# Kernel tuning notes

Hardware: AMD Instinct MI355X
Metric: run time of the kernel (lower is better)

## Reference

```python
"""Hybrid autoregressive decoder trunk: DEPTH post-norm (DeepNorm) layers.
Each layer has two sub-layers.
1. Gated parallel token-mixing sub-layer. Three branches read the same input through one combined input projection:
   (A) dilated sliding-window causal attention with (window, dilation) head groups (128,1), (512,4) and (2048,16), plus a shared T5 relative-position bias; per-head outputs of the groups are combined weighted by their softmax denominators.
   (B) chunked causal gMLP spatial gating.
   (C) S5 complex-diagonal state-space layer followed by a GLU.
   Each branch output is projected to D_MODEL, the branches are merged by per-channel sigmoid gates computed from the input, and one output projection follows.
2. SwiGLU FFN sub-layer.
Each sub-layer ends with x <- LayerNorm(alpha * x + sublayer(x)).
Input x: (BATCH, SEQ, D_MODEL) float32. Output: (BATCH, SEQ, D_MODEL).
"""
import math
import jax
import jax.numpy as jnp
from jax import lax
import numpy as np

D_MODEL = 2048
BATCH = 8
SEQ = 4096
DEPTH = 4

ATT_PATTERNS = ((128, 1), (512, 4), (2048, 16))
N_GROUPS_A = len(ATT_PATTERNS)
HEADS_PER_GROUP = 8
HEAD_DIM = 64
N_HEADS_A = N_GROUPS_A * HEADS_PER_GROUP
QKV_WIDTH_A = N_HEADS_A * HEAD_DIM
WIDTH_A = HEADS_PER_GROUP * HEAD_DIM
ATT_BLOCK = 128
N_REL_BUCKETS = 32
REL_MAX_DIST = 2048
NEG_INF = -1e30
CHUNK = 128
WIDTH_B = 768
N_GROUPS_B = 6
GROUP_B = WIDTH_B // N_GROUPS_B
WIDTH_C = 768
SSM_GROUP = 16
N_GROUPS_C = WIDTH_C // SSM_GROUP
SSM_STATE = 64
DT_MIN = 1e-3
DT_MAX = 1e-1
N_BRANCH = 3
D_FF = -(-8 * D_MODEL // (3 * 256)) * 256
ALPHA = (2 * DEPTH) ** 0.25
BETA = (8 * DEPTH) ** -0.25
IN_SPLIT = (QKV_WIDTH_A, QKV_WIDTH_A, QKV_WIDTH_A, 2 * WIDTH_B, WIDTH_C, N_BRANCH * D_MODEL)
IN_COLS = sum(IN_SPLIT)


def _layer_norm(x, g, b, eps=1e-5):
    xf = x.astype(jnp.float32)
    mu = jnp.mean(xf, axis=-1, keepdims=True)
    var = jnp.mean(jnp.square(xf - mu), axis=-1, keepdims=True)
    return ((xf - mu) * lax.rsqrt(var + eps) * g + b).astype(x.dtype)


def _t5_bucket(dist):
    max_exact = N_REL_BUCKETS // 2
    d = np.maximum(dist, 1).astype(np.float32)
    scale = (N_REL_BUCKETS - max_exact) / math.log(REL_MAX_DIST / max_exact)
    large = max_exact + (np.log(d / max_exact) * scale).astype(np.int32)
    large = np.minimum(large, N_REL_BUCKETS - 1)
    return np.where(dist < max_exact, dist, large).astype(np.int32)


def _band_steps():
    i = np.arange(ATT_BLOCK)[:, None]
    kk = np.arange(2 * ATT_BLOCK)[None, :]
    return ATT_BLOCK + i - kk


def _group_rel_bias(rel_bias, g, dilation):
    bucket = _t5_bucket(np.maximum(_band_steps(), 0) * dilation)
    cols = rel_bias[:, g * HEADS_PER_GROUP:(g + 1) * HEADS_PER_GROUP]
    return jnp.transpose(cols[bucket], (2, 0, 1)).astype(jnp.float32)


def _dilated_window_attention(q, k, v, bias, dilation, n_steps):
    '''Causal attention of position t over t - dilation*j, j = 0..n_steps.
    q, k, v: (B, S, H, hd). Returns o (B, S, H, hd) float32 and log-denominator (B, S, H).'''
    bsz, s, h, hd = q.shape
    L = s // dilation
    nb = -(-L // ATT_BLOCK)
    lp = nb * ATT_BLOCK

    def to_streams(t):
        t = t.reshape(bsz, L, dilation, h, hd).transpose(0, 2, 1, 3, 4)
        return jnp.pad(t, ((0, 0), (0, 0), (0, lp - L), (0, 0), (0, 0)))

    def to_band(t):
        t = jnp.pad(t, ((0, 0), (0, 0), (ATT_BLOCK, 0), (0, 0), (0, 0)))
        t = t.reshape(bsz, dilation, nb + 1, ATT_BLOCK, h, hd)
        return jnp.concatenate([t[:, :, :-1], t[:, :, 1:]], axis=3)

    qb = to_streams(q).reshape(bsz, dilation, nb, ATT_BLOCK, h, hd)
    kb = to_band(to_streams(k))
    vb = to_band(to_streams(v))
    steps = _band_steps()
    key_idx = (np.arange(nb)[:, None] - 1) * ATT_BLOCK + np.arange(2 * ATT_BLOCK)[None, :]
    mask = ((steps >= 0) & (steps <= n_steps))[None, None] & (key_idx >= 0)[:, None, None, :]
    logits = jnp.einsum('brnqhd,brnkhd->brnhqk', qb, kb, preferred_element_type=jnp.float32)
    logits = jnp.where(mask, logits * (hd ** -0.5) + bias, NEG_INF)
    m = jnp.max(logits, axis=-1, keepdims=True)
    p = jnp.exp(logits - m)
    den = jnp.sum(p, axis=-1, keepdims=True)
    o = jnp.einsum('brnhqk,brnkhd->brnqhd', p, vb.astype(jnp.float32)) / jnp.swapaxes(den, 3, 4)
    lse = jnp.swapaxes((m + jnp.log(den))[..., 0], 3, 4)
    o = o.reshape(bsz, dilation, lp, h, hd)[:, :, :L].transpose(0, 2, 1, 3, 4).reshape(bsz, s, h, hd)
    lse = lse.reshape(bsz, dilation, lp, h)[:, :, :L].transpose(0, 2, 1, 3).reshape(bsz, s, h)
    return o, lse


def _spatial_gating(z, ln_g, ln_b, w_s, b_s):
    '''z: (B, S, 2*WIDTH_B) after GELU. Returns u * (W_s LN(v) + b) within causal 128-chunks.'''
    bsz, s, _ = z.shape
    u, v = jnp.split(z, 2, axis=-1)
    v = _layer_norm(v, ln_g, ln_b)
    vc = v.reshape(bsz, s // CHUNK, CHUNK, N_GROUPS_B, GROUP_B)
    w = jnp.tril(w_s)
    mixed = jnp.einsum('gts,bnsgc->bntgc', w, vc) + jnp.transpose(b_s)[:, :, None]
    return u * mixed.reshape(bsz, s, WIDTH_B)


def _ssm_combine(e1, e2):
    a1r, a1i, b1r, b1i = e1
    a2r, a2i, b2r, b2i = e2
    return (a2r * a1r - a2i * a1i,
            a2r * a1i + a2i * a1r,
            a2r * b1r - a2i * b1i + b2r,
            a2r * b1i + a2i * b1r + b2i)


def _s5(u, lam_re, lam_im, log_dt, b_re, b_im, c_re, c_im, d_skip):
    '''u: (B, S, WIDTH_C). Per group g: x_t = Abar x_{t-1} + Bbar u_t; y_t = Re(C x_t) + D u_t.'''
    bsz, s, _ = u.shape
    f32 = jnp.float32
    uf = u.astype(f32)
    ug = uf.reshape(bsz, s, N_GROUPS_C, SSM_GROUP)
    lr = lam_re.astype(f32)
    li = lam_im.astype(f32)
    dt = jnp.exp(log_dt.astype(f32))[:, None]
    mag = jnp.exp(lr * dt)
    ab_re = mag * jnp.cos(li * dt)
    ab_im = mag * jnp.sin(li * dt)
    nrm = lr * lr + li * li
    cr = ((ab_re - 1.0) * lr + ab_im * li) / nrm
    ci = (ab_im * lr - (ab_re - 1.0) * li) / nrm
    bb_re = cr[..., None] * b_re - ci[..., None] * b_im
    bb_im = cr[..., None] * b_im + ci[..., None] * b_re
    bu_re = jnp.einsum('bsgh,gph->bsgp', ug, bb_re.astype(f32))
    bu_im = jnp.einsum('bsgh,gph->bsgp', ug, bb_im.astype(f32))
    a_re = jnp.broadcast_to(ab_re[None, None], (1, s, N_GROUPS_C, SSM_STATE))
    a_im = jnp.broadcast_to(ab_im[None, None], (1, s, N_GROUPS_C, SSM_STATE))
    _, _, xr, xi = lax.associative_scan(_ssm_combine, (a_re, a_im, bu_re, bu_im), axis=1)
    y = (jnp.einsum('bsgp,ghp->bsgh', xr, c_re.astype(f32))
         - jnp.einsum('bsgp,ghp->bsgh', xi, c_im.astype(f32)))
    return y.reshape(bsz, s, WIDTH_C) + d_skip.astype(f32) * uf


def setup_inputs(seed: int = 0) -> dict:
    key = jax.random.key(seed)
    ks = iter(jax.random.split(key, 32))
    nrm = lambda shape, scale: jax.random.normal(next(ks), shape, jnp.float32) * scale
    gain = lambda shape: 1.0 + nrm(shape, 0.02)
    n_idx = jnp.arange(SSM_STATE, dtype=jnp.float32)
    return {
        'x': nrm((BATCH, SEQ, D_MODEL), 1.0),
        'w_in': nrm((DEPTH, D_MODEL, IN_COLS), D_MODEL ** -0.5),
        'b_in': nrm((DEPTH, IN_COLS), 0.02),
        'rel_bias': nrm((N_REL_BUCKETS, N_HEADS_A), 0.1),
        'sgu_ln_g': gain((DEPTH, WIDTH_B)),
        'sgu_ln_b': nrm((DEPTH, WIDTH_B), 0.02),
        'w_s': nrm((DEPTH, N_GROUPS_B, CHUNK, CHUNK), CHUNK ** -0.5),
        'b_s': gain((DEPTH, N_GROUPS_B, CHUNK)),
        'lam_re': -0.5 + nrm((DEPTH, N_GROUPS_C, SSM_STATE), 0.01),
        'lam_im': math.pi * n_idx + nrm((DEPTH, N_GROUPS_C, SSM_STATE), 0.01),
        'log_dt': jax.random.uniform(next(ks), (DEPTH, N_GROUPS_C), jnp.float32,
                                     minval=math.log(DT_MIN), maxval=math.log(DT_MAX)),
        'b_re': nrm((DEPTH, N_GROUPS_C, SSM_STATE, SSM_GROUP), (2 * SSM_GROUP) ** -0.5),
        'b_im': nrm((DEPTH, N_GROUPS_C, SSM_STATE, SSM_GROUP), (2 * SSM_GROUP) ** -0.5),
        'c_re': nrm((DEPTH, N_GROUPS_C, SSM_GROUP, SSM_STATE), SSM_STATE ** -0.5),
        'c_im': nrm((DEPTH, N_GROUPS_C, SSM_GROUP, SSM_STATE), SSM_STATE ** -0.5),
        'd_skip': nrm((DEPTH, WIDTH_C), 1.0),
        'w_glu': nrm((DEPTH, WIDTH_C, WIDTH_C), WIDTH_C ** -0.5),
        'b_glu': nrm((DEPTH, WIDTH_C), 0.02),
        'w_pa': nrm((DEPTH, WIDTH_A, D_MODEL), WIDTH_A ** -0.5),
        'w_pb': nrm((DEPTH, WIDTH_B, D_MODEL), WIDTH_B ** -0.5),
        'w_pc': nrm((DEPTH, WIDTH_C, D_MODEL), WIDTH_C ** -0.5),
        'w_o': nrm((DEPTH, D_MODEL, D_MODEL), BETA * D_MODEL ** -0.5),
        'ln1_g': gain((DEPTH, D_MODEL)),
        'ln1_b': nrm((DEPTH, D_MODEL), 0.02),
        'w_ffn_in': nrm((DEPTH, D_MODEL, 2 * D_FF), D_MODEL ** -0.5),
        'w_ffn_out': nrm((DEPTH, D_FF, D_MODEL), BETA * D_FF ** -0.5),
        'ln2_g': gain((DEPTH, D_MODEL)),
        'ln2_b': nrm((DEPTH, D_MODEL), 0.02),
    }


def reference(x, w_in, b_in, rel_bias, sgu_ln_g, sgu_ln_b, w_s, b_s, lam_re, lam_im, log_dt,
              b_re, b_im, c_re, c_im, d_skip, w_glu, b_glu, w_pa, w_pb, w_pc, w_o,
              ln1_g, ln1_b, w_ffn_in, w_ffn_out, ln2_g, ln2_b):
    dt = x.dtype
    bsz, s, _ = x.shape
    offs = np.cumsum(IN_SPLIT)[:-1].tolist()
    group_bias = [_group_rel_bias(rel_bias, g, dil) for g, (_, dil) in enumerate(ATT_PATTERNS)]
    for l in range(DEPTH):
        proj = x @ w_in[l] + b_in[l]
        q, k, v, zb, uc, gl = jnp.split(proj, offs, axis=-1)
        q = q.reshape(bsz, s, N_HEADS_A, HEAD_DIM)
        k = k.reshape(bsz, s, N_HEADS_A, HEAD_DIM)
        v = v.reshape(bsz, s, N_HEADS_A, HEAD_DIM)
        outs, lses = [], []
        for g, (window, dil) in enumerate(ATT_PATTERNS):
            sl = slice(g * HEADS_PER_GROUP, (g + 1) * HEADS_PER_GROUP)
            o_g, lse_g = _dilated_window_attention(q[:, :, sl], k[:, :, sl], v[:, :, sl],
                                                   group_bias[g], dil, window // dil)
            outs.append(o_g)
            lses.append(lse_g)
        wts = jax.nn.softmax(jnp.stack(lses, axis=0), axis=0)
        ya = jnp.sum(wts[..., None] * jnp.stack(outs, axis=0), axis=0)
        ya = ya.reshape(bsz, s, WIDTH_A).astype(dt)
        yb = _spatial_gating(jax.nn.gelu(zb), sgu_ln_g[l], sgu_ln_b[l], w_s[l], b_s[l]).astype(dt)
        yc = jax.nn.gelu(_s5(uc, lam_re[l], lam_im[l], log_dt[l], b_re[l], b_im[l],
                             c_re[l], c_im[l], d_skip[l]))
        yc = (yc * jax.nn.sigmoid(yc @ w_glu[l] + b_glu[l])).astype(dt)
        gates = jax.nn.sigmoid(gl.reshape(bsz, s, N_BRANCH, D_MODEL))
        merged = (gates[:, :, 0] * (ya @ w_pa[l]) + gates[:, :, 1] * (yb @ w_pb[l])
                  + gates[:, :, 2] * (yc @ w_pc[l]))
        x = _layer_norm(ALPHA * x + merged @ w_o[l], ln1_g[l], ln1_b[l]).astype(dt)
        gate_f, up = jnp.split(x @ w_ffn_in[l], 2, axis=-1)
        f = (jax.nn.silu(gate_f) * up) @ w_ffn_out[l]
        x = _layer_norm(ALPHA * x + f, ln2_g[l], ln2_b[l]).astype(dt)
    return x
```

## Files before the change

kernel.hip:

```cpp
#include <hip/hip_runtime.h>
#include <cstdio>
#include <cstdint>

#ifndef MK_MULTI
#define MK_MULTI 0
#endif

#ifndef MK_REPEAT
#define MK_REPEAT (-1)
#endif
#define REP(tag) for (int rep_ = 0; rep_ < ((MK_REPEAT) == (tag) ? 2 : 1); ++rep_)
#define GAS __attribute__((address_space(1)))
#define LAS __attribute__((address_space(3)))
typedef unsigned short bf16_t;
typedef short bf16x8 __attribute__((ext_vector_type(8)));
typedef float f32x4 __attribute__((ext_vector_type(4)));
typedef float f32x2 __attribute__((ext_vector_type(2)));
typedef float f32x16 __attribute__((ext_vector_type(16)));
typedef unsigned u32x4 __attribute__((ext_vector_type(4)));
typedef unsigned u32x2 __attribute__((ext_vector_type(2)));

constexpr int DM = 2048, BATCH = 8, SEQ = 4096, DEPTH = 4, MTOK = BATCH * SEQ;
constexpr int NCOLS_IN = 13056, DFF = 5632;
constexpr float ALPHA = 1.681792830507429f;
// ... 272 lines not shown
    float* out; unsigned char* ws;
    int ph_lo, ph_hi;
};
enum { I_X = 0, I_WIN, I_BIN, I_REL, I_SLNG, I_SLNB, I_WS, I_BS, I_LRE, I_LIM, I_LDT, I_BRE, I_BIM, I_CRE, I_CIM, I_DSK, I_WGLU, I_BGLU, I_WPA, I_WPB, I_WPC, I_WO,
       I_LN1G, I_LN1B, I_WFF1, I_WFF2, I_LN2G, I_LN2B };

typedef const __attribute__((address_space(4))) unsigned char* kptr_t;
#define KIN(kp, i)  ((const float*)(const GAS float*)(*(const float* const __attribute__((address_space(4)))*)((kp) + 8 * (i))))
#define KOUT(kp)    ((float*)(GAS float*)(*(float* const __attribute__((address_space(4)))*)((kp) + 224)))
#define KWS(kp)     ((unsigned char*)(GAS unsigned char*)(*(unsigned char* const __attribute__((address_space(4)))*)((kp) + 232)))
static_assert(sizeof(Args) == 248, "Args layout");

#define EPI_ROWS_BEGIN  _Pragma("unroll") for (int ai = 0; ai < 2; ++ai) _Pragma("unroll") for (int m = 0; m < 4; ++m) { const int rl = ai * 128 + wr * 64 + m * 16 + fr;
#define EPI_ROWS_END    asm volatile("" ::: "memory"); }
#define EPI_LOADV(v, ai, bj, m) float v[8]; { const f32x4 a0 = acc[ai][bj][m][0], a1 = acc[ai][bj][m][1]; v[0] = a0[0]; v[1] = a0[1]; v[2] = a0[2]; v[3] = a0[3]; v[4] = a1[0]; v[5] = a1[1]; v[6] = a1[2]; v[7] = a1[3]; }

struct EpiInProj {
    static constexpr bool PERM = true;
    bf16_t *Q, *Kb, *U, *UC, *G; const float* bias;
    template <int MODE> __device__ __forceinline__ void run(const f32x4 (&acc)[2][2][4][2], bf16_t* base, int ld, int row0, int colt, int bcol0, int wr, int wc, int fr, int fq) const {
        f32x4 bv[2][2];
#pragma unroll
        for (int bj = 0; bj < 2; ++bj)
#pragma unroll
            for (int n = 0; n < 2; ++n) bv[bj][n] = *(const f32x4*)(bias + bcol0 + bj * 128 + 4 * n);
        EPI_ROWS_BEGIN
            bf16_t* rowp = base + (size_t)(row0 + rl) * ld + colt + wc * 32 + 8 * fq;
#pragma unroll
            for (int bj = 0; bj < 2; ++bj) { EPI_LOADV(v, ai, bj, m)
#pragma unroll
                for (int j = 0; j < 8; ++j) { float x = v[j] + bv[bj][j >> 2][j & 3];
                    if (MODE == 0) x *= 0.125f * LOG2E; else if (MODE == 2) x = gelu_tanh(x); else if (MODE == 3) x = fast_sigmoid(x);
                    v[j] = x; }
                *(u32x4*)(rowp + bj * 128) = pack8(v); }
        EPI_ROWS_END
    }
    __device__ __forceinline__ void operator()(const f32x4 (&acc)[2][2][4][2], const Unit& u, int wr, int wc, int fr, int fq) const {
        const int pn = u.pn, row0 = u.pm * 256, bcol0 = pn * 256 + wc * 32 + 8 * fq;
        if (pn < 6) run<0>(acc, Q, 1536, row0, pn * 256, bcol0, wr, wc, fr, fq);
        else if (pn < 12) run<1>(acc, Kb, 1536, row0, (pn - 6) * 256, bcol0, wr, wc, fr, fq);
        else if (pn < 15) run<2>(acc, U, 768, row0, (pn - 12) * 256, bcol0, wr, wc, fr, fq);
        else if (pn < 18) {
            f32x4 bv[2][2];
#pragma unroll
            for (int bj = 0; bj < 2; ++bj)
#pragma unroll
                for (int n = 0; n < 2; ++n) bv[bj][n] = *(const f32x4*)(bias + bcol0 + bj * 128 + 4 * n);
            EPI_ROWS_BEGIN
#pragma unroll
                for (int bj = 0; bj < 2; ++bj) { EPI_LOADV(v, ai, bj, m)
#pragma unroll
                    for (int j = 0; j < 8; ++j) v[j] += bv[bj][j >> 2][j & 3];
                    const int cc = (pn - 15) * 256 + bj * 128 + wc * 32 + 8 * fq;
                    *(u32x4*)(UC + ((size_t)(cc >> 4) * MTOK + row0 + rl) * 16 + (cc & 15)) = pack8(v); }
            EPI_ROWS_END
        }
        else run<3>(acc, G, 6144, row0, (pn - 18) * 256, bcol0, wr, wc, fr, fq);
    }
};
struct EpiSwap {
    static constexpr bool PERM = true;
    bf16_t *VT, *VGT; const float* bias; int nvt;
    __device__ __forceinline__ void operator()(const f32x4 (&acc)[2][2][4][2], const Unit& u, int wr, int wc, int fr, int fq) const {
        const bool isv = u.pm < nvt;
        bf16_t* base = isv ? VT + (size_t)u.pm * 256 * MTOK : VGT + (size_t)(u.pm - nvt) * 256 * MTOK;
        const int col0 = u.pn * 256 + wc * 32 + 8 * fq;
        EPI_ROWS_BEGIN
// ... 37 lines not shown
            for (int bj = 0; bj < 2; ++bj) { EPI_LOADV(v, ai, bj, m)
                const int col = u.pn * 256 + bj * 128 + wc * 32 + 8 * fq, h0 = col & 15;
                const size_t off = (size_t)g * MTOK * 16 + (size_t)(n0 + rl) * 1024 + col;
                float yi[8], uu[8]; unpack8(*(const u32x4*)(YI + off), yi); unpack8(*(const u32x4*)(UC + off), uu);
                const f32x4 d0 = *(const f32x4*)(dsk + g * 16 + h0), d1 = *(const f32x4*)(dsk + g * 16 + h0 + 4);
#pragma unroll
                for (int j = 0; j < 8; ++j) v[j] = gelu_tanh(v[j] + yi[j] + (j < 4 ? d0[j & 3] : d1[j & 3]) * uu[j]);
                *(u32x4*)(YC + off) = pack8(v); }
        EPI_ROWS_END
    }
};
struct EpiGlu {
    static constexpr bool PERM = true;
    const bf16_t* YC; const float* bias; bf16_t* YC2;
    __device__ __forceinline__ void operator()(const f32x4 (&acc)[2][2][4][2], const Unit& u, int wr, int wc, int fr, int fq) const {
        const int col0 = u.pn * 256 + wc * 32 + 8 * fq;
        EPI_ROWS_BEGIN
#pragma unroll
            for (int bj = 0; bj < 2; ++bj) { EPI_LOADV(v, ai, bj, m)
                const int col = col0 + bj * 128; const size_t off = (size_t)(u.pm * 256 + rl) * 768 + col;
                float y[8]; unpack8(*(const u32x4*)(YC + ((size_t)(col >> 4) * MTOK + (size_t)(u.pm * 256 + rl)) * 16 + (col & 15)), y);
                const f32x4 b0 = *(const f32x4*)(bias + col), b1 = *(const f32x4*)(bias + col + 4);
#pragma unroll
                for (int j = 0; j < 8; ++j) v[j] = y[j] * fast_sigmoid(v[j] + (j < 4 ? b0[j & 3] : b1[j & 3]));
                *(u32x4*)(YC2 + off) = pack8(v); }
        EPI_ROWS_END
    }
};
template <bool ACCUM> struct EpiMerge {
    static constexpr bool PERM = true;
    const bf16_t* G; bf16_t* O;
    __device__ __forceinline__ void operator()(const f32x4 (&acc)[2][2][4][2], const Unit& u, int wr, int wc, int fr, int fq) const {
        const int col0 = u.pn * 256 + wc * 32 + 8 * fq;
        EPI_ROWS_BEGIN
#pragma unroll
            for (int bj = 0; bj < 2; ++bj) { EPI_LOADV(v, ai, bj, m)
                const int col = col0 + bj * 128; const size_t r = (size_t)(u.pm * 256 + rl);
                float gt[8]; unpack8(*(const u32x4*)(G + r * 6144 + col), gt);
                bf16_t* op = O + r * 2048 + col;
                if (ACCUM) { float pv[8]; unpack8(*(const u32x4*)op, pv);
#pragma unroll
                    for (int j = 0; j < 8; ++j) v[j] = pv[j] + gt[j] * v[j]; }
                else {
#pragma unroll
                    for (int j = 0; j < 8; ++j) v[j] = gt[j] * v[j]; }
                *(u32x4*)op = pack8(v); }
        EPI_ROWS_END
    }
};
template <bool LN> struct EpiResid {
    static constexpr bool PERM = false;
    const float* xres; float* out; const f32x2* stat; const float* lng; const float* lnb;
    __device__ __forceinline__ void operator()(const f32x4 (&acc)[2][2][4][2], const Unit& u, int wr, int wc, int fr, int fq) const {
        const int col0 = u.pn * 256 + wc * 32 + 4 * fq;
        f32x4 gv[2][2], bv[2][2];
        if (LN) {
#pragma unroll
            for (int bj = 0; bj < 2; ++bj)
#pragma unroll
                for (int n = 0; n < 2; ++n) { gv[bj][n] = *(const f32x4*)(lng + col0 + bj * 128 + n * 16); bv[bj][n] = *(const f32x4*)(lnb + col0 + bj * 128 + n * 16); }
        }
        EPI_ROWS_BEGIN
            const size_t row = (size_t)(u.pm * 256 + rl), off = row * DM + col0;
            f32x2 st = {0.f, 1.f}; if (LN) st = stat[row];
#pragma unroll
            for (int bj = 0; bj < 2; ++bj)
#pragma unroll
                for (int n = 0; n < 2; ++n) { f32x4 xr = *(const f32x4*)(xres + off + bj * 128 + n * 16);
                    if (LN) xr = (xr - st.x) * st.y * gv[bj][n] + bv[bj][n];
                    *(f32x4*)(out + off + bj * 128 + n * 16) = xr * ALPHA + acc[ai][bj][m][n]; }
        EPI_ROWS_END
    }
};
struct EpiSwiglu {
    static constexpr bool PERM = true;
    bf16_t* H;
    __device__ __forceinline__ void operator()(const f32x4 (&acc)[2][2][4][2], const Unit& u, int wr, int wc, int fr, int fq) const {
        const int col0 = u.pn * 128 + wc * 32 + 8 * fq;
        EPI_ROWS_BEGIN
            { EPI_LOADV(gv, ai, 0, m) EPI_LOADV(uv, ai, 1, m)
#pragma unroll
              for (int j = 0; j < 8; ++j) gv[j] = silu(gv[j]) * uv[j];
              *(u32x4*)(H + (size_t)(u.pm * 256 + rl) * DFF + col0) = pack8(gv); }
        EPI_ROWS_END
    }
};

struct Frame {
    LAS unsigned char* lds;
    int tid, lane, wave, vcu, G;
};

__device__ __forceinline__ void transpose_item(const float* W, int K, int N, bf16_t* WT, int k0, int n0s, int n0d, LAS float* scr, int lane) {
    float wv[32];
#pragma unroll
    for (int i = 0; i < 32; ++i) wv[i] = W[(size_t)(k0 + 2 * i + (lane >> 5)) * N + n0s + (lane & 31)];
#pragma unroll
    for (int i = 0; i < 32; ++i) scr[(2 * i + (lane >> 5)) * 33 + (lane & 31)] = wv[i];
    asm volatile("s_waitcnt lgkmcnt(0)" ::: "memory");
    const int c = lane & 7;
#pragma unroll
    for (int j = 0; j < 4; ++j) { const int n = (lane >> 3) + 8 * j; const LAS float* s = scr + (8 * c) * 33 + n;
        u32x4 o; o.x = cvt_pk_bf16(s[0 * 33], s[1 * 33]); o.y = cvt_pk_bf16(s[2 * 33], s[3 * 33]); o.z = cvt_pk_bf16(s[4 * 33], s[5 * 33]); o.w = cvt_pk_bf16(s[6 * 33], s[7 * 33]);
        *(u32x4*)(WT + (size_t)(n0d + n) * K + k0 + 8 * c) = o; }
    asm volatile("s_waitcnt lgkmcnt(0)" ::: "memory");
}
__device__ __forceinline__ int inproj_src_col(int d) {
    if (d < 3072) return d;
    if (d < 3840) return 4608 + (d - 3072);
    if (d < 4608) return 6144 + (d - 3840);
    if (d < 10752) return 6912 + (d - 4608);
    if (d < 11264) return 3072 + (d - 10752);
    if (d < 12032) return 5376 + (d - 11264);
    return 3072 + 512 + (d - 12032);
}
__device__ __forceinline__ int ff1_src_col(int d) { const int pn = d >> 8, w = d & 255; return (w < 128) ? (128 * pn + w) : (DFF + 128 * pn + (w - 128)); }
// ... 132 lines not shown
    const int lane = F.lane, q = lane & 31, hh = lane >> 5, w = F.wave;
    u32x4 kr[6], vr[6];
#define ATT_DECODE(u_) const int g = (u_) >> 10, r_ = (u_) & 1023, b = r_ >> 7, r2_ = r_ & 127, h = r2_ >> 4, blk8 = r2_ & 15; \
        const int dil = (g == 0) ? 1 : (g == 1 ? 4 : 16), Ls = SEQ / dil, nb8 = Ls / 256; const int c = blk8 / nb8, M0 = (blk8 % nb8) * 256, gh = g * 8 + h;
#define ATT_FETCH(u_) do { ATT_DECODE(u_) \
        _Pragma("unroll") for (int i = 0; i < 6; ++i) { const int idx = F.tid + 512 * i, row = idx >> 3, ch = idx & 7; int pos = M0 - 128 + row; pos = pos < 0 ? 0 : pos; \
            kr[i] = *(const u32x4*)(Kb + ((size_t)b * SEQ + (size_t)pos * dil + c) * 1536 + gh * 64 + ch * 8); } \
        _Pragma("unroll") for (int i = 0; i < 6; ++i) { const int idx = F.tid + 512 * i, dim = idx / 48, ch = idx % 48; int pos = M0 - 128 + ch * 8; pos = pos < 0 ? 0 : pos; \
            vr[i] = *(const u32x4*)(VT + (size_t)(gh * 64 + dim) * MTOK + (size_t)b * SEQ + (size_t)c * Ls + pos); } } while (0)
    if (F.vcu < 3072) ATT_FETCH(F.vcu);
    for (int u = F.vcu; u < 3072; u += F.G) {
        ATT_DECODE(u)
        const size_t tq = (size_t)b * SEQ + (size_t)(M0 + 32 * w + q) * dil + c;
        bf16_t* qrow = Qb + tq * 1536 + gh * 64;
        bf16x8 qf[4];
#pragma unroll
        for (int s = 0; s < 4; ++s) qf[s] = *(const bf16x8*)(qrow + s * 16 + hh * 8);
#pragma unroll
        for (int i = 0; i < 6; ++i) { const int idx = F.tid + 512 * i, row = idx >> 3, ch = idx & 7; *(LAS u32x4*)(lk + row * ATT_KROW + ch * 16) = kr[i]; }
#pragma unroll
        for (int i = 0; i < 6; ++i) { const int idx = F.tid + 512 * i, dim = idx / 48, ch = idx % 48; LAS unsigned char* d = lv + dim * ATT_VROW + ch * 16;
            *(LAS u32x2*)d = (u32x2){vr[i].x, vr[i].y}; *(LAS u32x2*)(d + 8) = (u32x2){vr[i].z, vr[i].w}; }
        if (u + F.G < 3072) ATT_FETCH(u + F.G);
        __syncthreads();
        const int jmin = (M0 == 0 && w < 4) ? 4 - w : 0;
        const LAS float* tb = tab + gh * 192;
        f32x16 sc[5];
        float mx = -3.0e38f;
#pragma unroll
        for (int j = 0; j < 5; ++j) {
            const LAS unsigned char* krow = lk + (32 * w + 32 * j + q) * ATT_KROW + hh * 16;
            f32x16 acc;
#pragma unroll
            for (int i = 0; i < 16; ++i) acc[i] = 0.f;
#pragma unroll
            for (int s = 0; s < 4; ++s) { const bf16x8 kf = *(const LAS bf16x8*)(krow + s * 32); acc = __builtin_amdgcn_mfma_f32_32x32x16_bf16(kf, qf[s], acc, 0, 0, 0); }
            const float tmask = (j < jmin) ? -1.0e30f : 0.f;
#pragma unroll
            for (int i = 0; i < 16; ++i) { const int ki = (i & 3) + 8 * (i >> 2) + 4 * hh; const float v = acc[i] + tb[159 + q - 32 * j - ki] + tmask; acc[i] = v; mx = fmaxf(mx, v); }
            sc[j] = acc;
        }
        mx = fmaxf(mx, shfl_xor_l(mx, 32, lane));
        float den = 0.f;
        f32x16 o0, o1;
#pragma unroll
        for (int i = 0; i < 16; ++i) { o0[i] = 0.f; o1[i] = 0.f; }
#pragma unroll
        for (int j = 0; j < 5; ++j) {
            float p[16];
#pragma unroll
            for (int i = 0; i < 16; ++i) { p[i] = __builtin_amdgcn_exp2f(sc[j][i] - mx); den += p[i]; }
#pragma unroll
            for (int s = 0; s < 2; ++s) {
                union { bf16x8 v; unsigned w4[4]; } pf;
#pragma unroll
                for (int e = 0; e < 4; ++e) pf.w4[e] = cvt_pk_bf16(p[8 * s + 2 * e], p[8 * s + 2 * e + 1]);
#pragma unroll
                for (int d = 0; d < 2; ++d) {
                    const LAS unsigned char* vrow = lv + (d * 32 + q) * ATT_VROW + (32 * w + 32 * j + 16 * s + 4 * hh) * 2;
                    union { bf16x8 v; u32x2 h2[2]; } vf;
                    vf.h2[0] = *(const LAS u32x2*)vrow; vf.h2[1] = *(const LAS u32x2*)(vrow + 16);
                    if (d == 0) o0 = __builtin_amdgcn_mfma_f32_32x32x16_bf16(vf.v, pf.v, o0, 0, 0, 0);
                    else        o1 = __builtin_amdgcn_mfma_f32_32x32x16_bf16(vf.v, pf.v, o1, 0, 0, 0);
                }
            }
        }
        den += shfl_xor_l(den, 32, lane);
        const float rden = 1.0f / den;
        bf16_t* orow = dry ? (bf16_t*)(ws + WS_YC) + tq * 1536 + gh * 64 : qrow;
#pragma unroll
        for (int d = 0; d < 2; ++d)
#pragma unroll
// ... 70 lines not shown
    const int gt = F.vcu * 512 + F.tid, NGT = F.G * 512;
    const f32x2* PW = (const f32x2*)(ws + WS_TAB + (size_t)l * TAB_LAYER + TAB_PW);
    const float* E = (const float*)(ws + WS_E); bf16_t* XIN = (bf16_t*)(ws + WS_XIN);
    for (int i = gt; i < BATCH * 48 * 64; i += NGT) {
        const int p = i & 63, g = (i >> 6) % 48, b = (i >> 6) / 48;
        const f32x2 aT = PW[(size_t)(g * 64 + p) * 65 + 64];
        float xr = 0.f, xi = 0.f;
        for (int c = 0; c < 64; ++c) {
            const int n = b * 64 + c;
            bf16_t* xo = XIN + ((size_t)g * 512 + n) * 256;
            xo[p] = (bf16_t)(cvt_pk_bf16(xr, 0.f) & 0xffffu); xo[64 + p] = (bf16_t)(cvt_pk_bf16(xi, 0.f) & 0xffffu); xo[128 + p] = 0; xo[192 + p] = 0;
            const float er = E[((size_t)n * 48 + g) * 128 + p], ei = E[((size_t)n * 48 + g) * 128 + 64 + p];
            const float nr = aT.x * xr - aT.y * xi + er, ni = aT.x * xi + aT.y * xr + ei; xr = nr; xi = ni;
        }
    }
    const bf16_t* O = (const bf16_t*)(ws + WS_Q); const float* LSE = (const float*)(ws + WS_LSE); bf16_t* YA = (bf16_t*)(ws + WS_YA);
    for (size_t i = gt; i < (size_t)MTOK * 64; i += NGT) {
        const size_t tok = i >> 6; const int h = (int)(i >> 3) & 7, ch = (int)i & 7;
        const float l0 = LSE[tok * 24 + h], l1 = LSE[tok * 24 + 8 + h], l2 = LSE[tok * 24 + 16 + h];
        const float mx = fmaxf(l0, fmaxf(l1, l2));
        float w0 = __builtin_amdgcn_exp2f((l0 - mx) * LOG2E), w1 = __builtin_amdgcn_exp2f((l1 - mx) * LOG2E), w2 = __builtin_amdgcn_exp2f((l2 - mx) * LOG2E);
        const float rs = 1.0f / (w0 + w1 + w2); w0 *= rs; w1 *= rs; w2 *= rs;
        float o0[8], o1[8], o2[8];
        unpack8(*(const u32x4*)(O + tok * 1536 + h * 64 + ch * 8), o0); unpack8(*(const u32x4*)(O + tok * 1536 + 512 + h * 64 + ch * 8), o1); unpack8(*(const u32x4*)(O + tok * 1536 + 1024 + h * 64 + ch * 8), o2);
#pragma unroll
        for (int j = 0; j < 8; ++j) o0[j] = w0 * o0[j] + w1 * o1[j] + w2 * o2[j];
        *(u32x4*)(YA + tok * 512 + h * 64 + ch * 8) = pack8(o0);
    }
}

__device__ __forceinline__ void phase_ln(const Frame& F, kptr_t kp, const float* gam, const float* bet, bool final_out) {
    const int gw = F.vcu * NWAVES + F.wave, NGW = F.G * NWAVES;
    bf16_t* XB = (bf16_t*)(KWS(kp) + WS_XB); f32x2* STAT = (f32x2*)(KWS(kp) + WS_STAT);
    for (int r = gw; r < MTOK; r += NGW) {
        f32x4* xr = (f32x4*)(KOUT(kp) + (size_t)r * DM) + F.lane;
        f32x4 v[8]; float s = 0.f;
#pragma unroll
        for (int j = 0; j < 8; ++j) { v[j] = xr[64 * j]; s += (v[j][0] + v[j][1]) + (v[j][2] + v[j][3]); }
        const float mean = wave_sum(s, F.lane) * (1.0f / DM); float s2 = 0.f;
#pragma unroll
        for (int j = 0; j < 8; ++j) { v[j] = v[j] - mean; s2 += (v[j][0] * v[j][0] + v[j][1] * v[j][1]) + (v[j][2] * v[j][2] + v[j][3] * v[j][3]); }
        const float rstd = 1.0f / sqrtf(wave_sum(s2, F.lane) * (1.0f / DM) + LN_EPS);
        if (F.lane == 0) STAT[r] = (f32x2){mean, rstd};
        u32x2* ob = (u32x2*)(XB + (size_t)r * DM) + F.lane;
#pragma unroll
        for (int j = 0; j < 8; ++j) { const f32x4 gg = *((const f32x4*)gam + F.lane + 64 * j), bb = *((const f32x4*)bet + F.lane + 64 * j);
            const f32x4 o = v[j] * rstd * gg + bb;
            if (final_out) xr[64 * j] = o;
            else { u32x2 w; w.x = cvt_pk_bf16(o[0], o[1]); w.y = cvt_pk_bf16(o[2], o[3]); ob[64 * j] = w; } }
    }
}

__global__ void __launch_bounds__(NWAVES * 64, 2) mk_fwd(Args args) {
    extern __shared__ __attribute__((aligned(16))) unsigned char lds_raw[];
    LAS unsigned char* const lds = (LAS unsigned char*)lds_raw;
    int wave_s = __builtin_amdgcn_readfirstlane((int)threadIdx.x >> 6); asm volatile("" : "+s"(wave_s));
    for (int u = threadIdx.x; u < (LDS_BYTES - LDSCTL_OFF) / 4; u += NWAVES * 64) ((LAS unsigned*)(lds + LDSCTL_OFF))[u] = 0u;
    __syncthreads();
#if MK_MULTI
#define GRID_BAR() do {} while (0)
#else
    (void)xcd_barrier_post((unsigned*)(args.ws + WS_CTL) + CW_BAR, (volatile LAS unsigned*)(lds + MISC_OFF) + 8);
#define GRID_BAR() do { PH_REFRESH(); unsigned* bp_ = (unsigned*)(ws + WS_CTL) + CW_BAR; asm volatile("" : "+s"(bp_)); XcdBarrier b_; b_.bar = bp_; b_.x = xb_xcc_id(); b_.st = (volatile LAS unsigned*)(lds + MISC_OFF) + 8; xcd_barrier(b_, F.tid == 0); } while (0)
#endif
    const int lo = args.ph_lo, hi = args.ph_hi;
#define IN(k) (lo <= (k) && (k) < hi)
#define SEAM(k) do { if (IN((k) + 1)) GRID_BAR(); } while (0)
    LAS unsigned char* const ring = lds + RING_OFF;

#define PH_BEGIN() kptr_t kp = (kptr_t)__builtin_amdgcn_kernarg_segment_ptr(); asm volatile("" : "+s"(kp)); unsigned char* ws = KWS(kp); \
        int bx = (int)blockIdx.x; asm volatile("" : "+s"(bx)); unsigned wz_ = (unsigned)wave_s << 6; asm volatile("" : "+s"(wz_)); int tid_ = (int)__builtin_amdgcn_mbcnt_hi(~0u, __builtin_amdgcn_mbcnt_lo(~0u, wz_)); int G_ = (int)gridDim.x; asm volatile("" : "+s"(G_)); \
        Frame F; F.lds = lds; F.tid = tid_; F.lane = tid_ & 63; F.wave = wave_s; F.G = G_; F.vcu = (G_ % 8 == 0) ? (bx % 8) * (G_ / 8) + bx / 8 : bx;
#define PH_REFRESH() do { unsigned wz2_ = (unsigned)wave_s << 6; asm volatile("" : "+s"(wz2_)); F.tid = (int)__builtin_amdgcn_mbcnt_hi(~0u, __builtin_amdgcn_mbcnt_lo(~0u, wz2_)); F.lane = F.tid & 63; } while (0)
    if (IN(0)) { PH_BEGIN(); phase_tables(F, kp); SEAM(0); }
    if (IN(1)) { PH_BEGIN(); REP(1) phase_kj(F, kp); SEAM(1); }
    for (int l = 0; l < DEPTH; ++l) {
        const int pb = 2 + l * NPH;
        if (IN(pb + 0)) { PH_BEGIN(); REP(0) phase_convert(F, kp, l); REP(2) phase_s5mats(F, kp, l); SEAM(pb + 0); }
        if (IN(pb + 1)) { PH_BEGIN(); REP(3) {
            const float* biasr = (const float*)(ws + WS_MISC + MS_BIASR);
            { pg8::DenseSched S; S.init(ws + WS_XB, ws + WS_WIN, MTOK, 10752, DM, F.G, bx);
              EpiInProj E{(bf16_t*)(ws + WS_Q), (bf16_t*)(ws + WS_K), (bf16_t*)(ws + WS_U), (bf16_t*)(ws + WS_UC), (bf16_t*)(ws + WS_GATES), biasr};
// ... 28 lines not shown
            phase_attention(F, kp, false);
            SEAM(pb + 2);
        }
        if (IN(pb + 3)) { PH_BEGIN(); REP(5) phase_carry_combine(F, kp, l); SEAM(pb + 3); }
        if (IN(pb + 4)) { PH_BEGIN(); REP(6) { PH_REFRESH();
            pg8::GroupSched S; S.nM = 2; S.nN = 4; S.nwg = 384; S.G = F.G; S.c = bx; S.toep = 0;
            S.A = (const char*)(ws + WS_XIN); S.gA = (size_t)512 * 256 * 2; S.tA = (size_t)256 * 256 * 2;
            S.B = (const char*)(ws + WS_S5QM); S.gB = (size_t)1024 * 256 * 2; S.tB = (size_t)256 * 256 * 2;
            EpiS5B E{(const bf16_t*)(ws + WS_YI), (const bf16_t*)(ws + WS_UC), KIN(kp, I_DSK) + l * 768, (bf16_t*)(ws + WS_YC)};
            pg8::gemm_phase(F.tid, ring, 256, pg8::dense_op(256), pg8::dense_op(256), S, E); }
            SEAM(pb + 4);
        }
        if (IN(pb + 5)) { PH_BEGIN(); REP(7) { PH_REFRESH();
            pg8::DenseSched S; S.init(ws + WS_YC, ws + WS_WGLU, MTOK, 768, 768, F.G, bx); S.tA = (size_t)256 * 32;
            pg8::OpDesc dA; dA.rs = 32u; dA.ks = 4u * (unsigned)MTOK * 32u; dA.cshift = 4; dA.cstride = (unsigned)MTOK * 32u;
            EpiGlu E{(const bf16_t*)(ws + WS_YC), KIN(kp, I_BGLU) + l * 768, (bf16_t*)(ws + WS_YC2)};
            pg8::gemm_phase(F.tid, ring, 768, dA, pg8::dense_op(768), S, E); }
            SEAM(pb + 5);
        }
        if (IN(pb + 6)) { PH_BEGIN();
            { pg8::DenseSched S; S.init(ws + WS_YA, ws + WS_WPA, MTOK, DM, 512, F.G, bx);
              EpiMerge<false> E{(const bf16_t*)(ws + WS_GATES), (bf16_t*)(ws + WS_MERGED)};
              pg8::gemm_phase(F.tid, ring, 512, pg8::dense_op(512), pg8::dense_op(512), S, E); }
            PH_REFRESH();
            { pg8::DenseSched S; S.init(ws + WS_YB, ws + WS_WPB, MTOK, DM, 768, F.G, bx);
              EpiMerge<true> E{(const bf16_t*)(ws + WS_GATES) + 2048, (bf16_t*)(ws + WS_MERGED)};
              pg8::gemm_phase(F.tid, ring, 768, pg8::dense_op(768), pg8::dense_op(768), S, E); }
            PH_REFRESH();
            { pg8::DenseSched S; S.init(ws + WS_YC2, ws + WS_WPC, MTOK, DM, 768, F.G, bx);
              EpiMerge<true> E{(const bf16_t*)(ws + WS_GATES) + 4096, (bf16_t*)(ws + WS_MERGED)};
              pg8::gemm_phase(F.tid, ring, 768, pg8::dense_op(768), pg8::dense_op(768), S, E); }
            SEAM(pb + 6);
        }
        if (IN(pb + 7)) { PH_BEGIN();
            pg8::DenseSched S; S.init(ws + WS_MERGED, ws + WS_WO, MTOK, DM, DM, F.G, bx);
            const f32x2* stat = (const f32x2*)(ws + WS_STAT);
            if (l == 0) { EpiResid<false> E{KIN(kp, I_X), KOUT(kp), stat, nullptr, nullptr};
                pg8::gemm_phase(F.tid, ring, DM, pg8::dense_op(DM), pg8::dense_op(DM), S, E); }
            else { EpiResid<true> E{(const float*)KOUT(kp), KOUT(kp), stat, KIN(kp, I_LN2G) + (l - 1) * DM, KIN(kp, I_LN2B) + (l - 1) * DM};
                pg8::gemm_phase(F.tid, ring, DM, pg8::dense_op(DM), pg8::dense_op(DM), S, E); }
            SEAM(pb + 7);
        }
        if (IN(pb + 8)) { PH_BEGIN(); phase_ln(F, kp, KIN(kp, I_LN1G) + l * DM, KIN(kp, I_LN1B) + l * DM, false); SEAM(pb + 8); }
        if (IN(pb + 9)) { PH_BEGIN();
            pg8::DenseSched S; S.init(ws + WS_XB, ws + WS_WFF1, MTOK, 2 * DFF, DM, F.G, bx);
            EpiSwiglu E{(bf16_t*)(ws + WS_H)};
            pg8::gemm_phase(F.tid, ring, DM, pg8::dense_op(DM), pg8::dense_op(DM), S, E);
#if MK_REPEAT == 11
            PH_REFRESH(); asm volatile("" : "+s"(bx)); S.init(ws + WS_XB, ws + WS_WFF1, MTOK, 2 * DFF, DM, F.G, bx);
            pg8::gemm_phase(F.tid, ring, DM, pg8::dense_op(DM), pg8::dense_op(DM), S, E);
#endif
            SEAM(pb + 9);
        }
        if (IN(pb + 10)) { PH_BEGIN();
            pg8::DenseSched S; S.init(ws + WS_H, ws + WS_WFF2, MTOK, DM, DFF, F.G, bx);
            EpiResid<true> E{(const float*)KOUT(kp), KOUT(kp), (const f32x2*)(ws + WS_STAT), KIN(kp, I_LN1G) + l * DM, KIN(kp, I_LN1B) + l * DM};
            pg8::gemm_phase(F.tid, ring, DFF, pg8::dense_op(DFF), pg8::dense_op(DFF), S, E);
            SEAM(pb + 10);
        }
        if (IN(pb + 11)) { PH_BEGIN(); phase_ln(F, kp, KIN(kp, I_LN2G) + l * DM, KIN(kp, I_LN2B) + l * DM, l + 1 == DEPTH); SEAM(pb + 11); }
    }
#undef IN
#undef SEAM
}

extern "C" void kernel_launch(void* const* d_in, const int* in_sizes, int n_in, void* d_out, int out_size, void* d_ws, size_t ws_size, hipStream_t stream) {
    static int grid = 0;
    if (grid == 0) {
        if (n_in != 28 || out_size != MTOK * DM || ws_size < WS_END) { fprintf(stderr, "kernel_launch: unexpected problem (n_in %d, out %d, ws %zu, need %zu)\n", n_in, out_size, ws_size, (size_t)WS_END); grid = -1; return; }
        int dev = 0, cus = 0, per_cu = 0;
        if (hipGetDevice(&dev) != hipSuccess || hipDeviceGetAttribute(&cus, hipDeviceAttributeMultiprocessorCount, dev) != hipSuccess) { grid = -1; return; }
        if (hipFuncSetAttribute((const void*)mk_fwd, hipFuncAttributeMaxDynamicSharedMemorySize, LDS_BYTES) != hipSuccess) { fprintf(stderr, "kernel_launch: hipFuncSetAttribute failed\n"); grid = -1; return; }
        if (hipOccupancyMaxActiveBlocksPerMultiprocessor(&per_cu, (const void*)mk_fwd, NWAVES * 64, LDS_BYTES) != hipSuccess || per_cu < 1) { fprintf(stderr, "kernel_launch: occupancy query says %d\n", per_cu); }
        (void)hipGetLastError();
        grid = cus;
    }
    if (grid < 0) return;
    (void)hipMemsetAsync((char*)d_ws + WS_CTL, 0, CTL_ZERO_BYTES, stream);
    Args a{};
    for (int i = 0; i < 28; ++i) a.in[i] = (const float*)d_in[i];
    a.out = (float*)d_out; a.ws = (unsigned char*)d_ws;
#if MK_MULTI
    for (int p = 0; p < 2 + DEPTH * NPH; ++p) { a.ph_lo = p; a.ph_hi = p + 1; hipLaunchKernelGGL(mk_fwd, dim3(grid), dim3(NWAVES * 64), LDS_BYTES, stream, a); }
#else
    a.ph_lo = 0; a.ph_hi = 2 + DEPTH * NPH;
    hipLaunchKernelGGL(mk_fwd, dim3(grid), dim3(NWAVES * 64), LDS_BYTES, stream, a);
#endif
    const hipError_t le = hipPeekAtLastError();
    if (le != hipSuccess) fprintf(stderr, "kernel_launch: launch failed: %s\n", hipGetErrorName(le));
}
```

Measured before the change: 18.58 ms.

## Emit bf16 residual copy in GEMM epilogue, LN reads bf16, batch epilogue loads

The residual epilogue now also writes a bf16 copy of the pre-norm sum, so the LayerNorm phase reads bf16 rows instead of fp32 to compute its stats and normalized output. Merge and residual epilogues are restructured to issue all global loads before compute, exposing more memory-level parallelism. Some epilogue stores become nontemporal, and attention seeds the MFMA accumulator with the bias and mask instead of adding them afterward. LN statistics now come from bf16-rounded values, which slightly changes numerics. Extra epilogue writes are added, and timing-repeat probe blocks are reorganized.

```diff
diff --git a/kernel.hip b/kernel.hip
--- a/kernel.hip
+++ b/kernel.hip
@@ -328,7 +328,7 @@
                 for (int j = 0; j < 8; ++j) { float x = v[j] + bv[bj][j >> 2][j & 3];
                     if (MODE == 0) x *= 0.125f * LOG2E; else if (MODE == 2) x = gelu_tanh(x); else if (MODE == 3) x = fast_sigmoid(x);
                     v[j] = x; }
-                *(u32x4*)(rowp + bj * 128) = pack8(v); }
+                __builtin_nontemporal_store(pack8(v), (u32x4*)(rowp + bj * 128)); }
         EPI_ROWS_END
     }
     __device__ __forceinline__ void operator()(const f32x4 (&acc)[2][2][4][2], const Unit& u, int wr, int wc, int fr, int fq) const {
@@ -432,25 +432,34 @@
     const bf16_t* G; bf16_t* O;
     __device__ __forceinline__ void operator()(const f32x4 (&acc)[2][2][4][2], const Unit& u, int wr, int wc, int fr, int fq) const {
         const int col0 = u.pn * 256 + wc * 32 + 8 * fq;
-        EPI_ROWS_BEGIN
-#pragma unroll
-            for (int bj = 0; bj < 2; ++bj) { EPI_LOADV(v, ai, bj, m)
-                const int col = col0 + bj * 128; const size_t r = (size_t)(u.pm * 256 + rl);
-                float gt[8]; unpack8(*(const u32x4*)(G + r * 6144 + col), gt);
-                bf16_t* op = O + r * 2048 + col;
-                if (ACCUM) { float pv[8]; unpack8(*(const u32x4*)op, pv);
-#pragma unroll
-                    for (int j = 0; j < 8; ++j) v[j] = pv[j] + gt[j] * v[j]; }
-                else {
-#pragma unroll
-                    for (int j = 0; j < 8; ++j) v[j] = gt[j] * v[j]; }
-                *(u32x4*)op = pack8(v); }
-        EPI_ROWS_END
+#pragma unroll
+        for (int ai = 0; ai < 2; ++ai) {
+            u32x4 gw[4][2], pw[4][2];
+#pragma unroll
+            for (int m = 0; m < 4; ++m)
+#pragma unroll
+                for (int bj = 0; bj < 2; ++bj) { const size_t r = (size_t)(u.pm * 256 + ai * 128 + wr * 64 + m * 16 + fr); const int col = col0 + bj * 128;
+                    gw[m][bj] = *(const u32x4*)(G + r * 6144 + col); if (ACCUM) pw[m][bj] = *(const u32x4*)(O + r * 2048 + col); }
+#pragma unroll
+            for (int m = 0; m < 4; ++m)
+#pragma unroll
+                for (int bj = 0; bj < 2; ++bj) { const size_t r = (size_t)(u.pm * 256 + ai * 128 + wr * 64 + m * 16 + fr); const int col = col0 + bj * 128;
+                    EPI_LOADV(v, ai, bj, m)
+                    float gt[8]; unpack8(gw[m][bj], gt);
+                    if (ACCUM) { float pv[8]; unpack8(pw[m][bj], pv);
+#pragma unroll
+                        for (int j = 0; j < 8; ++j) v[j] = pv[j] + gt[j] * v[j]; }
+                    else {
+#pragma unroll
+                        for (int j = 0; j < 8; ++j) v[j] = gt[j] * v[j]; }
+                    *(u32x4*)(O + r * 2048 + col) = pack8(v); }
+            asm volatile("" ::: "memory");
+        }
     }
 };
 template <bool LN> struct EpiResid {
     static constexpr bool PERM = false;
-    const float* xres; float* out; const f32x2* stat; const float* lng; const float* lnb;
+    const float* xres; float* out; const f32x2* stat; const float* lng; const float* lnb; bf16_t* yb;
     __device__ __forceinline__ void operator()(const f32x4 (&acc)[2][2][4][2], const Unit& u, int wr, int wc, int fr, int fq) const {
         const int col0 = u.pn * 256 + wc * 32 + 4 * fq;
         f32x4 gv[2][2], bv[2][2];
@@ -460,16 +469,29 @@
 #pragma unroll
                 for (int n = 0; n < 2; ++n) { gv[bj][n] = *(const f32x4*)(lng + col0 + bj * 128 + n * 16); bv[bj][n] = *(const f32x4*)(lnb + col0 + bj * 128 + n * 16); }
         }
-        EPI_ROWS_BEGIN
-            const size_t row = (size_t)(u.pm * 256 + rl), off = row * DM + col0;
-            f32x2 st = {0.f, 1.f}; if (LN) st = stat[row];
-#pragma unroll
-            for (int bj = 0; bj < 2; ++bj)
-#pragma unroll
-                for (int n = 0; n < 2; ++n) { f32x4 xr = *(const f32x4*)(xres + off + bj * 128 + n * 16);
-                    if (LN) xr = (xr - st.x) * st.y * gv[bj][n] + bv[bj][n];
-                    *(f32x4*)(out + off + bj * 128 + n * 16) = xr * ALPHA + acc[ai][bj][m][n]; }
-        EPI_ROWS_END
+#pragma unroll
+        for (int h2 = 0; h2 < 4; ++h2) {
+            const int ai = h2 >> 1, m0 = (h2 & 1) * 2;
+            f32x4 xr[2][2][2]; f32x2 st[2];
+#pragma unroll
+            for (int mm = 0; mm < 2; ++mm) { const size_t row = (size_t)(u.pm * 256 + ai * 128 + wr * 64 + (m0 + mm) * 16 + fr), off = row * DM + col0;
+                st[mm] = (f32x2){0.f, 1.f}; if (LN) st[mm] = stat[row];
+#pragma unroll
+                for (int bj = 0; bj < 2; ++bj)
+#pragma unroll
+                    for (int n = 0; n < 2; ++n) xr[mm][bj][n] = *(const f32x4*)(xres + off + bj * 128 + n * 16); }
+#pragma unroll
+            for (int mm = 0; mm < 2; ++mm) { const size_t row = (size_t)(u.pm * 256 + ai * 128 + wr * 64 + (m0 + mm) * 16 + fr), off = row * DM + col0;
+#pragma unroll
+                for (int bj = 0; bj < 2; ++bj)
+#pragma unroll
+                    for (int n = 0; n < 2; ++n) { f32x4 x = xr[mm][bj][n];
+                        if (LN) x = (x - st[mm].x) * st[mm].y * gv[bj][n] + bv[bj][n];
+                        const f32x4 y = x * ALPHA + acc[ai][bj][m0 + mm][n];
+                        *(f32x4*)(out + off + bj * 128 + n * 16) = y;
+                        u32x2 w; w.x = cvt_pk_bf16(y[0], y[1]); w.y = cvt_pk_bf16(y[2], y[3]); *(u32x2*)(yb + off + bj * 128 + n * 16) = w; } }
+            asm volatile("" ::: "memory");
+        }
     }
 };
 struct EpiSwiglu {
@@ -481,7 +503,7 @@
             { EPI_LOADV(gv, ai, 0, m) EPI_LOADV(uv, ai, 1, m)
 #pragma unroll
               for (int j = 0; j < 8; ++j) gv[j] = silu(gv[j]) * uv[j];
-              *(u32x4*)(H + (size_t)(u.pm * 256 + rl) * DFF + col0) = pack8(gv); }
+              __builtin_nontemporal_store(pack8(gv), (u32x4*)(H + (size_t)(u.pm * 256 + rl) * DFF + col0)); }
         EPI_ROWS_END
     }
 };
@@ -680,12 +702,14 @@
             const LAS unsigned char* krow = lk + (32 * w + 32 * j + q) * ATT_KROW + hh * 16;
             f32x16 acc;
 #pragma unroll
-            for (int i = 0; i < 16; ++i) acc[i] = 0.f;
+            for (int i = 0; i < 16; ++i) { const int ki = (i & 3) + 8 * (i >> 2) + 4 * hh; acc[i] = tb[159 + q - 32 * j - ki]; }
+            if (j < jmin) {
+#pragma unroll
+                for (int i = 0; i < 16; ++i) acc[i] = -1.0e30f; }
 #pragma unroll
             for (int s = 0; s < 4; ++s) { const bf16x8 kf = *(const LAS bf16x8*)(krow + s * 32); acc = __builtin_amdgcn_mfma_f32_32x32x16_bf16(kf, qf[s], acc, 0, 0, 0); }
-            const float tmask = (j < jmin) ? -1.0e30f : 0.f;
-#pragma unroll
-            for (int i = 0; i < 16; ++i) { const int ki = (i & 3) + 8 * (i >> 2) + 4 * hh; const float v = acc[i] + tb[159 + q - 32 * j - ki] + tmask; acc[i] = v; mx = fmaxf(mx, v); }
+#pragma unroll
+            for (int i = 0; i < 16; ++i) mx = fmaxf(mx, acc[i]);
             sc[j] = acc;
         }
         mx = fmaxf(mx, shfl_xor_l(mx, 32, lane));
@@ -822,22 +846,40 @@
 __device__ __forceinline__ void phase_ln(const Frame& F, kptr_t kp, const float* gam, const float* bet, bool final_out) {
     const int gw = F.vcu * NWAVES + F.wave, NGW = F.G * NWAVES;
     bf16_t* XB = (bf16_t*)(KWS(kp) + WS_XB); f32x2* STAT = (f32x2*)(KWS(kp) + WS_STAT);
-    for (int r = gw; r < MTOK; r += NGW) {
-        f32x4* xr = (f32x4*)(KOUT(kp) + (size_t)r * DM) + F.lane;
-        f32x4 v[8]; float s = 0.f;
-#pragma unroll
-        for (int j = 0; j < 8; ++j) { v[j] = xr[64 * j]; s += (v[j][0] + v[j][1]) + (v[j][2] + v[j][3]); }
-        const float mean = wave_sum(s, F.lane) * (1.0f / DM); float s2 = 0.f;
-#pragma unroll
-        for (int j = 0; j < 8; ++j) { v[j] = v[j] - mean; s2 += (v[j][0] * v[j][0] + v[j][1] * v[j][1]) + (v[j][2] * v[j][2] + v[j][3] * v[j][3]); }
-        const float rstd = 1.0f / sqrtf(wave_sum(s2, F.lane) * (1.0f / DM) + LN_EPS);
-        if (F.lane == 0) STAT[r] = (f32x2){mean, rstd};
-        u32x2* ob = (u32x2*)(XB + (size_t)r * DM) + F.lane;
-#pragma unroll
-        for (int j = 0; j < 8; ++j) { const f32x4 gg = *((const f32x4*)gam + F.lane + 64 * j), bb = *((const f32x4*)bet + F.lane + 64 * j);
-            const f32x4 o = v[j] * rstd * gg + bb;
-            if (final_out) xr[64 * j] = o;
-            else { u32x2 w; w.x = cvt_pk_bf16(o[0], o[1]); w.y = cvt_pk_bf16(o[2], o[3]); ob[64 * j] = w; } }
+    if (final_out) {
+        for (int r = gw; r < MTOK; r += NGW) {
+            f32x4* xr = (f32x4*)(KOUT(kp) + (size_t)r * DM) + F.lane;
+            f32x4 v[8]; float s = 0.f;
+#pragma unroll
+            for (int j = 0; j < 8; ++j) { v[j] = xr[64 * j]; s += (v[j][0] + v[j][1]) + (v[j][2] + v[j][3]); }
+            const float mean = wave_sum(s, F.lane) * (1.0f / DM); float s2 = 0.f;
+#pragma unroll
+            for (int j = 0; j < 8; ++j) { v[j] = v[j] - mean; s2 += (v[j][0] * v[j][0] + v[j][1] * v[j][1]) + (v[j][2] * v[j][2] + v[j][3] * v[j][3]); }
+            const float rstd = 1.0f / sqrtf(wave_sum(s2, F.lane) * (1.0f / DM) + LN_EPS);
+#pragma unroll
+            for (int j = 0; j < 8; ++j) { const f32x4 gg = *((const f32x4*)gam + F.lane + 64 * j), bb = *((const f32x4*)bet + F.lane + 64 * j); xr[64 * j] = v[j] * rstd * gg + bb; }
+        }
+    } else {
+        for (int r = gw; r < MTOK; r += NGW) {
+            u32x4* xb = (u32x4*)(XB + (size_t)r * DM) + F.lane;
+            float v[4][8]; float s = 0.f;
+#pragma unroll
+            for (int j = 0; j < 4; ++j) { unpack8(xb[64 * j], v[j]);
+#pragma unroll
+                for (int i = 0; i < 8; ++i) s += v[j][i]; }
+            const float mean = wave_sum(s, F.lane) * (1.0f / DM); float s2 = 0.f;
+#pragma unroll
+            for (int j = 0; j < 4; ++j)
+#pragma unroll
+                for (int i = 0; i < 8; ++i) { v[j][i] -= mean; s2 += v[j][i] * v[j][i]; }
+            const float rstd = 1.0f / sqrtf(wave_sum(s2, F.lane) * (1.0f / DM) + LN_EPS);
+            if (F.lane == 0) STAT[r] = (f32x2){mean, rstd};
+#pragma unroll
+            for (int j = 0; j < 4; ++j) { const int c0 = 512 * j + 8 * F.lane; const f32x4 g0 = *(const f32x4*)(gam + c0), g1 = *(const f32x4*)(gam + c0 + 4), b0 = *(const f32x4*)(bet + c0), b1 = *(const f32x4*)(bet + c0 + 4);
+#pragma unroll
+                for (int i = 0; i < 8; ++i) v[j][i] = v[j][i] * rstd * (i < 4 ? g0[i & 3] : g1[i & 3]) + (i < 4 ? b0[i & 3] : b1[i & 3]);
+                xb[64 * j] = pack8(v[j]); }
+        }
     }
 }
 
@@ -932,32 +974,65 @@
               pg8::gemm_phase(F.tid, ring, 768, pg8::dense_op(768), pg8::dense_op(768), S, E); }
             SEAM(pb + 6);
         }
+#if MK_REPEAT == 8
+        if (IN(pb + 6)) { PH_BEGIN();
+            { pg8::DenseSched S; S.init(ws + WS_YA, ws + WS_WPA, MTOK, DM, 512, F.G, bx);
+              EpiMerge<false> E{(const bf16_t*)(ws + WS_GATES), (bf16_t*)(ws + WS_MERGED)};
+              pg8::gemm_phase(F.tid, ring, 512, pg8::dense_op(512), pg8::dense_op(512), S, E); }
+            PH_REFRESH();
+            { pg8::DenseSched S; S.init(ws + WS_YB, ws + WS_WPB, MTOK, DM, 768, F.G, bx);
+              EpiMerge<true> E{(const bf16_t*)(ws + WS_GATES) + 2048, (bf16_t*)(ws + WS_MERGED)};
+              pg8::gemm_phase(F.tid, ring, 768, pg8::dense_op(768), pg8::dense_op(768), S, E); }
+            PH_REFRESH();
+            { pg8::DenseSched S; S.init(ws + WS_YC2, ws + WS_WPC, MTOK, DM, 768, F.G, bx);
+              EpiMerge<true> E{(const bf16_t*)(ws + WS_GATES) + 4096, (bf16_t*)(ws + WS_MERGED)};
+              pg8::gemm_phase(F.tid, ring, 768, pg8::dense_op(768), pg8::dense_op(768), S, E); }
+            GRID_BAR();
+        }
+#endif
         if (IN(pb + 7)) { PH_BEGIN();
             pg8::DenseSched S; S.init(ws + WS_MERGED, ws + WS_WO, MTOK, DM, DM, F.G, bx);
             const f32x2* stat = (const f32x2*)(ws + WS_STAT);
-            if (l == 0) { EpiResid<false> E{KIN(kp, I_X), KOUT(kp), stat, nullptr, nullptr};
+            if (l == 0) { EpiResid<false> E{KIN(kp, I_X), KOUT(kp), stat, nullptr, nullptr, (bf16_t*)(ws + WS_XB)};
                 pg8::gemm_phase(F.tid, ring, DM, pg8::dense_op(DM), pg8::dense_op(DM), S, E); }
-            else { EpiResid<true> E{(const float*)KOUT(kp), KOUT(kp), stat, KIN(kp, I_LN2G) + (l - 1) * DM, KIN(kp, I_LN2B) + (l - 1) * DM};
+            else { EpiResid<true> E{(const float*)KOUT(kp), KOUT(kp), stat, KIN(kp, I_LN2G) + (l - 1) * DM, KIN(kp, I_LN2B) + (l - 1) * DM, (bf16_t*)(ws + WS_XB)};
                 pg8::gemm_phase(F.tid, ring, DM, pg8::dense_op(DM), pg8::dense_op(DM), S, E); }
             SEAM(pb + 7);
         }
+#if MK_REPEAT == 9
+        if (IN(pb + 7)) { PH_BEGIN(); GRID_BAR();
+            pg8::DenseSched S; S.init(ws + WS_MERGED, ws + WS_WO, MTOK, DM, DM, F.G, bx);
+            EpiResid<true> E{(const float*)KOUT(kp), (float*)(ws + WS_GATES), (const f32x2*)(ws + WS_STAT), KIN(kp, I_LN2G), KIN(kp, I_LN2B), (bf16_t*)(ws + WS_VGT)};
+            pg8::gemm_phase(F.tid, ring, DM, pg8::dense_op(DM), pg8::dense_op(DM), S, E);
+        }
+#endif
         if (IN(pb + 8)) { PH_BEGIN(); phase_ln(F, kp, KIN(kp, I_LN1G) + l * DM, KIN(kp, I_LN1B) + l * DM, false); SEAM(pb + 8); }
         if (IN(pb + 9)) { PH_BEGIN();
             pg8::DenseSched S; S.init(ws + WS_XB, ws + WS_WFF1, MTOK, 2 * DFF, DM, F.G, bx);
             EpiSwiglu E{(bf16_t*)(ws + WS_H)};
             pg8::gemm_phase(F.tid, ring, DM, pg8::dense_op(DM), pg8::dense_op(DM), S, E);
-#if MK_REPEAT == 11
-            PH_REFRESH(); asm volatile("" : "+s"(bx)); S.init(ws + WS_XB, ws + WS_WFF1, MTOK, 2 * DFF, DM, F.G, bx);
-            pg8::gemm_phase(F.tid, ring, DM, pg8::dense_op(DM), pg8::dense_op(DM), S, E);
-#endif
             SEAM(pb + 9);
         }
         if (IN(pb + 10)) { PH_BEGIN();
             pg8::DenseSched S; S.init(ws + WS_H, ws + WS_WFF2, MTOK, DM, DFF, F.G, bx);
-            EpiResid<true> E{(const float*)KOUT(kp), KOUT(kp), (const f32x2*)(ws + WS_STAT), KIN(kp, I_LN1G) + l * DM, KIN(kp, I_LN1B) + l * DM};
+            EpiResid<true> E{(const float*)KOUT(kp), KOUT(kp), (const f32x2*)(ws + WS_STAT), KIN(kp, I_LN1G) + l * DM, KIN(kp, I_LN1B) + l * DM, (bf16_t*)(ws + WS_XB)};
             pg8::gemm_phase(F.tid, ring, DFF, pg8::dense_op(DFF), pg8::dense_op(DFF), S, E);
             SEAM(pb + 10);
         }
+#if MK_REPEAT == 11
+        if (IN(pb + 9)) { PH_BEGIN(); GRID_BAR();
+            pg8::DenseSched S; S.init(ws + WS_XB, ws + WS_WFF1, MTOK, 2 * DFF, DM, F.G, bx);
+            EpiSwiglu E{(bf16_t*)(ws + WS_H)};
+            pg8::gemm_phase(F.tid, ring, DM, pg8::dense_op(DM), pg8::dense_op(DM), S, E);
+        }
+#endif
+#if MK_REPEAT == 12
+        if (IN(pb + 10)) { PH_BEGIN(); GRID_BAR();
+            pg8::DenseSched S; S.init(ws + WS_H, ws + WS_WFF2, MTOK, DM, DFF, F.G, bx);
+            EpiResid<true> E{(const float*)KOUT(kp), (float*)(ws + WS_Q), (const f32x2*)(ws + WS_STAT), KIN(kp, I_LN1G) + l * DM, KIN(kp, I_LN1B) + l * DM, (bf16_t*)(ws + WS_VGT)};
+            pg8::gemm_phase(F.tid, ring, DFF, pg8::dense_op(DFF), pg8::dense_op(DFF), S, E);
+        }
+#endif
         if (IN(pb + 11)) { PH_BEGIN(); phase_ln(F, kp, KIN(kp, I_LN2G) + l * DM, KIN(kp, I_LN2B) + l * DM, l + 1 == DEPTH); SEAM(pb + 11); }
     }
 #undef IN
```

After: 18.51 ms. Within noise of the previous version (-0.4%).
